# Optimization experiments

Measured on AMD Instinct MI355X. Metric: run time of the kernel, lower is better.

The kernel has to match this reference:

```python
import math
import jax, jax.numpy as jnp
from jax import lax

D_MODEL = 1024
BATCH = 8
SEQ = 2048
DEPTH = 4

N_META = 16
N_MIXERS = 2
N_FOX = (DEPTH + 1) // 2
N_RWKV = DEPTH // 2
D_INNER = D_MODEL
FOX_HEAD_DIM = 64
FOX_HEADS = D_INNER // FOX_HEAD_DIM
Q_BLOCK = 128
FOX_IN = 4 * D_INNER + FOX_HEADS
RWKV_HEAD = 64
RWKV_HEADS = D_INNER // RWKV_HEAD
LORA_W = 64
LORA_A = 64
RWKV_IN = 4 * D_INNER + LORA_W + LORA_A
NORM_EPS = 1e-6
GN_EPS = 64e-5
DECAY_SCALE = math.exp(-0.5)


def _rmsnorm(x, g):
    xf = x.astype(jnp.float32)
    y = xf * lax.rsqrt(jnp.mean(xf * xf, axis=-1, keepdims=True) + NORM_EPS)
    return (y * g.astype(jnp.float32)).astype(x.dtype)


def _heads(t, n_heads, head_dim):
    B, L, _ = t.shape
    return t.reshape(B, L, n_heads, head_dim).transpose(0, 2, 1, 3)


def _fox_mixer(u, w_in, b_f, w_out):
    B, L, _ = u.shape
    p = u @ w_in
    q, k, v, gate, f_logit = jnp.split(p, [D_INNER, 2 * D_INNER, 3 * D_INNER, 4 * D_INNER], axis=-1)
    q = _heads(q, FOX_HEADS, FOX_HEAD_DIM) * (FOX_HEAD_DIM ** -0.5)
    k = _heads(k, FOX_HEADS, FOX_HEAD_DIM)
    v = _heads(v, FOX_HEADS, FOX_HEAD_DIM)
    log_f = jax.nn.log_sigmoid((f_logit + b_f).astype(jnp.float32))
    cum = jnp.cumsum(log_f, axis=1).transpose(0, 2, 1)
    outs = []
    for start in range(0, L, Q_BLOCK):
        stop = min(start + Q_BLOCK, L)
        logits = jnp.einsum('bhqd,bhkd->bhqk', q[:, :, start:stop], k[:, :, :stop]).astype(jnp.float32)
        logits = logits + cum[:, :, start:stop, None] - cum[:, :, None, :stop]
        causal = jnp.arange(stop)[None, :] <= jnp.arange(start, stop)[:, None]
        logits = jnp.where(causal, logits, -jnp.inf)
        prob = jax.nn.softmax(logits, axis=-1).astype(v.dtype)
        outs.append(jnp.einsum('bhqk,bhkd->bhqd', prob, v[:, :, :stop]))
    o = jnp.concatenate(outs, axis=2).transpose(0, 2, 1, 3).reshape(B, L, D_INNER)
    return (o * jax.nn.silu(gate)) @ w_out


def _wkv7_scan(r, decay, k, v, a_vec, b_vec):
    B, L, H, N = r.shape

    def step(S, inp):
        r_t, w_t, k_t, v_t, a_t, b_t = inp
        sa = jnp.einsum('bhvk,bhk->bhv', S, a_t)
        S = S * w_t[:, :, None, :] + sa[..., None] * b_t[:, :, None, :] + v_t[..., None] * k_t[:, :, None, :]
        return S, jnp.einsum('bhvk,bhk->bhv', S, r_t)

    seq = tuple(jnp.moveaxis(t, 1, 0) for t in (r, decay, k, v, a_vec, b_vec))
    S0 = jnp.zeros((B, H, N, N), jnp.float32)
    _, y = lax.scan(step, S0, seq)
    return jnp.moveaxis(y, 0, 1)


def _rwkv7_mixer(u, w_in, mu, w0, w_up, a0, a_up, k_k, k_a, r_k, ln_w, ln_b, w_out):
    B, L, _ = u.shape
    f32 = jnp.float32
    p = u @ w_in
    p_prev = jnp.pad(p, ((0, 0), (1, 0), (0, 0)))[:, :L]
    p = p + (p_prev - p) * mu
    r, k, v, gate, wd, ad = jnp.split(
        p, [D_INNER, 2 * D_INNER, 3 * D_INNER, 4 * D_INNER, 4 * D_INNER + LORA_W], axis=-1)
    w_log = (w0 + jnp.tanh(wd) @ w_up).astype(f32)
    decay = jnp.exp(-DECAY_SCALE * jax.nn.sigmoid(w_log))
    a = jax.nn.sigmoid((a0 + ad @ a_up).astype(f32))
    r = r.astype(f32)
    k = k.astype(f32)
    v = v.astype(f32)
    hs = lambda t: t.reshape(B, L, RWKV_HEADS, RWKV_HEAD)
    kk = hs(k * k_k.astype(f32))
    kk = kk / jnp.maximum(jnp.linalg.norm(kk, axis=-1, keepdims=True), 1e-12)
    k = k * (1.0 + (a - 1.0) * k_a.astype(f32))
    r_h, k_h, v_h = hs(r), hs(k), hs(v)
    y = _wkv7_scan(r_h, hs(decay), k_h, v_h, -kk, kk * hs(a))
    mean = jnp.mean(y, axis=-1, keepdims=True)
    var = jnp.mean(jnp.square(y - mean), axis=-1, keepdims=True)
    y = (y - mean) * lax.rsqrt(var + GN_EPS)
    y = y * ln_w.astype(f32).reshape(RWKV_HEADS, RWKV_HEAD) + ln_b.astype(f32).reshape(RWKV_HEADS, RWKV_HEAD)
    bonus = jnp.sum(r_h * k_h * r_k.astype(f32), axis=-1, keepdims=True) * v_h
    y = (y + bonus).reshape(B, L, D_INNER).astype(u.dtype)
    return (y * jax.nn.silu(gate)) @ w_out


def setup_inputs(seed: int = 0) -> dict:
    key = jax.random.key(seed)
    ks = jax.random.split(key, 20)
    f32 = jnp.float32
    D = D_MODEL
    nrm = lambda kk, shape, s: jax.random.normal(kk, shape, f32) * s
    return {
        'x': nrm(ks[0], (BATCH, SEQ, D), 1.0),
        'meta_tokens': nrm(ks[1], (N_META, D), 1.0),
        'norm_pre': 1.0 + nrm(ks[2], (DEPTH, D), 0.02),
        'norm_post': 1.0 + nrm(ks[3], (DEPTH, D), 0.02),
        'fox_w_in': nrm(ks[4], (N_FOX, D, FOX_IN), D ** -0.5),
        'fox_b_f': jax.random.uniform(ks[5], (N_FOX, FOX_HEADS), f32, 1.0, 5.0),
        'fox_w_out': nrm(ks[6], (N_FOX, D_INNER, D), D_INNER ** -0.5),
        'rwkv_w_in': nrm(ks[7], (N_RWKV, D, RWKV_IN), D ** -0.5),
        'rwkv_mu': jax.random.uniform(ks[8], (N_RWKV, RWKV_IN), f32, 0.0, 1.0),
        'rwkv_w0': -0.5 + nrm(ks[9], (N_RWKV, D_INNER), 0.5),
        'rwkv_w_up': nrm(ks[10], (N_RWKV, LORA_W, D_INNER), 0.5 * LORA_W ** -0.5),
        'rwkv_a0': nrm(ks[11], (N_RWKV, D_INNER), 0.1),
        'rwkv_a_up': nrm(ks[12], (N_RWKV, LORA_A, D_INNER), 0.5 * LORA_A ** -0.5),
        'rwkv_k_k': 0.85 + nrm(ks[13], (N_RWKV, D_INNER), 0.05),
        'rwkv_k_a': 1.0 + nrm(ks[14], (N_RWKV, D_INNER), 0.05),
        'rwkv_r_k': nrm(ks[15], (N_RWKV, RWKV_HEADS, RWKV_HEAD), 0.1),
        'rwkv_ln_w': 1.0 + nrm(ks[16], (N_RWKV, D_INNER), 0.02),
        'rwkv_ln_b': nrm(ks[17], (N_RWKV, D_INNER), 0.02),
        'rwkv_w_out': nrm(ks[18], (N_RWKV, D_INNER, D), D_INNER ** -0.5),
    }


def reference(x, meta_tokens, norm_pre, norm_post, fox_w_in, fox_b_f, fox_w_out,
              rwkv_w_in, rwkv_mu, rwkv_w0, rwkv_w_up, rwkv_a0, rwkv_a_up, rwkv_k_k,
              rwkv_k_a, rwkv_r_k, rwkv_ln_w, rwkv_ln_b, rwkv_w_out):
    B = x.shape[0]
    meta = jnp.broadcast_to(meta_tokens[None].astype(x.dtype), (B, N_META, D_MODEL))
    h = jnp.concatenate([meta, x], axis=1)
    for i in range(DEPTH):
        j = i // N_MIXERS
        u = _rmsnorm(h, norm_pre[i])
        if i % N_MIXERS == 0:
            m = _fox_mixer(u, fox_w_in[j], fox_b_f[j], fox_w_out[j])
        else:
            m = _rwkv7_mixer(u, rwkv_w_in[j], rwkv_mu[j], rwkv_w0[j], rwkv_w_up[j], rwkv_a0[j],
                             rwkv_a_up[j], rwkv_k_k[j], rwkv_k_a[j], rwkv_r_k[j], rwkv_ln_w[j],
                             rwkv_ln_b[j], rwkv_w_out[j])
        h = h + _rmsnorm(m, norm_post[i])
    return h[:, N_META:]
```

## Files before the change

### kernel.hip

```cpp
#include <hip/hip_runtime.h>
#include <hip/hip_cooperative_groups.h>
#include <cstdio>
#include <cstdint>
namespace cg = cooperative_groups;
__device__ __forceinline__ int opaque_tid() { int t = threadIdx.x; asm volatile("" : "+v"(t)); return t; }
__device__ __forceinline__ int opaque_bid() { int t = blockIdx.x; asm volatile("" : "+s"(t)); return t; }
__device__ __forceinline__ int opaque_grid() { int t = gridDim.x; asm volatile("" : "+s"(t)); return t; }
namespace pg8 {
#define PG8_LAS __attribute__((address_space(3)))
typedef unsigned short bf16_t;
typedef short bf16x8 __attribute__((ext_vector_type(8)));
typedef float f32x4 __attribute__((ext_vector_type(4)));
typedef unsigned u32x4 __attribute__((ext_vector_type(4)));
constexpr int BM = 256, BK = 64, HALF = 128, HTB = HALF * BK * 2  , STAGE_BYTES = 8 * HTB, NXCD = 8, WGM = 8;

__host__ __device__ __forceinline__ int lds_byte(int r, int c) { const int st = (r >> 4) * 2 + (c >> 5), rr = r & 15, cc = c & 31, ob = rr * 64 + cc * 2; return st * 1024 + (ob ^ (((ob >> 9) & 1) << 5)); }
__host__ __device__ __forceinline__ void stage_rc(int b, int& R, int& C) { const int st = b / 1024, sb = b % 1024, swz = sb ^ (((sb >> 9) & 1) << 5); R = (st >> 1) * 16 + swz / 64; C = (st & 1) * 32 + (swz % 64) / 2; }
__host__ __device__ __forceinline__ int perm32(int rho) { const int n = rho >> 4, i = rho & 15; return 8 * (i >> 2) + 4 * n + (i & 3); }

struct Unit { int pm, pn; };
struct Gemm { const bf16_t* A; const bf16_t* Bt; int M, N, K; };

struct StaticOrder {
    int nM, nN, nwg, G, c;
    __host__ __device__ void init(int M, int N, int G_, int c_) { nM = M / BM; nN = N / BM; nwg = nM * nN; G = G_; c = c_; }
    __host__ __device__ bool next(int i, Unit& u) const {
        const long L = (long)i * G + c; if (L >= nwg) return false;
        int wgid = (int)L; { const int q = nwg / NXCD, r = nwg % NXCD, xcd = wgid % NXCD, off = wgid / NXCD; wgid = (xcd < r ? xcd * (q + 1) : r * (q + 1) + (xcd - r) * q) + off; }
        const int nig = WGM * nN, gid = wgid / nig, fm = gid * WGM, gsz = (nM - fm) < WGM ? (nM - fm) : WGM;
        u.pm = fm + ((wgid % nig) % gsz); u.pn = (wgid % nig) / gsz; return true;
    }
    __device__ __forceinline__ void a_ready(const Unit&) const {}
    __device__ __forceinline__ void done(const Unit&) const {}
};

__device__ __forceinline__ unsigned cvt_pk_bf16(float lo, float hi) { unsigned r; asm volatile("v_cvt_pk_bf16_f32 %0, %1, %2" : "=v"(r) : "v"(lo), "v"(hi)); return r; }
typedef float f32x2 __attribute__((ext_vector_type(2)));
typedef __bf16 bf16x2_t __attribute__((ext_vector_type(2)));
__device__ __forceinline__ unsigned pk2(float lo, float hi) { f32x2 v = {lo, hi}; bf16x2_t b = __builtin_convertvector(v, bf16x2_t); return __builtin_bit_cast(unsigned, b); }
struct EpiP {
    static constexpr bool PERM = true, AFTER_DRAIN = false;
    bf16_t* P; bf16_t* PL; float qscale; int qcols;
    __device__ __forceinline__ void operator()(const f32x4 (&acc)[2][2][4][2], const Unit& u, int wr, int wc, int fr, int fq) const {
        const int row0 = u.pm * BM + wr * 64 + fr; const int colt = u.pn * BM;
        bf16_t* base; int ldc, c0;
        if (colt < 4096) { base = P; ldc = 4096; c0 = colt; } else { base = PL; ldc = 256; c0 = colt - 4096; }
        const float sc = (colt < qcols) ? qscale : 1.f;
        const int col0 = c0 + wc * 32 + 8 * fq;
#pragma unroll
        for (int ai = 0; ai < 2; ++ai)
#pragma unroll
            for (int m = 0; m < 4; ++m) { bf16_t* rowp = base + (size_t)(row0 + ai * HALF + m * 16) * ldc + col0;
#pragma unroll
                for (int bj = 0; bj < 2; ++bj) { const f32x4 v0 = acc[ai][bj][m][0] * sc, v1 = acc[ai][bj][m][1] * sc;
                    u32x4 w; w.x = pk2(v0[0], v0[1]); w.y = pk2(v0[2], v0[3]); w.z = pk2(v1[0], v1[1]); w.w = pk2(v1[2], v1[3]);
                    *(u32x4*)(rowp + bj * HALF) = w; } }
    }
};
struct EpiF32 {
    static constexpr bool PERM = false, AFTER_DRAIN = false;
    float* O; int ldc;
    __device__ __forceinline__ void operator()(const f32x4 (&acc)[2][2][4][2], const Unit& u, int wr, int wc, int fr, int fq) const {
        const int row0 = u.pm * BM + wr * 64 + fr; const int col0 = u.pn * BM + wc * 32 + 4 * fq;
#pragma unroll
        for (int ai = 0; ai < 2; ++ai)
#pragma unroll
            for (int m = 0; m < 4; ++m) { float* rowp = O + (size_t)(row0 + ai * HALF + m * 16) * ldc + col0;
#pragma unroll
                for (int bj = 0; bj < 2; ++bj)
#pragma unroll
                    for (int n = 0; n < 2; ++n) *(f32x4*)(rowp + bj * HALF + n * 16) = acc[ai][bj][m][n]; }
    }
};
template <class Epi, class Sched, bool ALIGN_EPI = false, bool SP2 = false>
__device__ __forceinline__ void gemm_phase(PG8_LAS unsigned char* lds, const Gemm g, const Sched& S, const Epi& E) {
    const int tid = opaque_tid(), wid = __builtin_amdgcn_readfirstlane(tid >> 6), lane = tid & 63, wr = wid >> 2, wc = wid & 3, fr = lane & 15, fq = lane >> 4;
    const int K = g.K, nt = K / BK;
    unsigned voffA[2], voffB[2];
#pragma unroll
    for (int i = 0; i < 2; ++i) { int R, C; stage_rc(tid * 16 + i * 8192, R, C); const int Rb = Epi::PERM ? ((R & ~31) + perm32(R & 31)) : R;
        voffA[i] = (unsigned)(R * K + C) * 2u; voffB[i] = (unsigned)(Rb * K + C) * 2u; }
    const size_t kstep = (size_t)(BK * 2);
    const size_t hstep = (size_t)HALF * K * 2;
    const size_t tstep = 2 * hstep;
    const unsigned ldsw = (unsigned)wid * 1024u;
    const int aoff = lds_byte(wr * 64 + fr, fq * 8), boff = lds_byte(wc * 32 + fr, fq * 8);
#define PG8_SA(b, h) (((b) * 2 + (h)) * HTB)
#define PG8_SB(b, h) ((4 + (b) * 2 + (h)) * HTB)
#define PG8_STAGE(bufoff, gbase, voff) do { _Pragma("unroll") for (int _i = 0; _i < 2; ++_i) \
        __builtin_amdgcn_global_load_lds((const unsigned*)((const char*)(gbase) + (voff)[_i]), (PG8_LAS unsigned*)(lds + (bufoff) + ldsw + _i * 8192), 16, 0, 0); } while (0)
#define PG8_LDA(dst, b, h) do { _Pragma("unroll") for (int m = 0; m < 4; ++m) _Pragma("unroll") for (int k = 0; k < 2; ++k) dst[m][k] = *(const PG8_LAS bf16x8*)(lds + PG8_SA(b, h) + aoff + m * 2048 + k * 1024); } while (0)
#define PG8_LDB(dst, b, h) do { _Pragma("unroll") for (int n = 0; n < 2; ++n) _Pragma("unroll") for (int k = 0; k < 2; ++k) dst[n][k] = *(const PG8_LAS bf16x8*)(lds + PG8_SB(b, h) + boff + n * 2048 + k * 1024); } while (0)
#define PG8_MMA(ai, bj, At, Bt) do { __builtin_amdgcn_s_setprio(1); _Pragma("unroll") for (int m = 0; m < 4; ++m) _Pragma("unroll") for (int n = 0; n < 2; ++n) _Pragma("unroll") for (int k = 0; k < 2; ++k) \
        acc[ai][bj][m][n] = __builtin_amdgcn_mfma_f32_16x16x32_bf16(Bt[n][k], At[m][k], acc[ai][bj][m][n], 0, 0, 0); __builtin_amdgcn_s_setprio(0); } while (0)
#define PG8_WAIT_V(n) asm volatile("s_waitcnt vmcnt(" #n ")" ::: "memory")
#define PG8_WAIT_L(n) asm volatile("s_waitcnt lgkmcnt(" #n ")" ::: "memory")
#define PG8_BAR __builtin_amdgcn_s_barrier()
#define PG8_SCHED __builtin_amdgcn_sched_barrier(0)
    Unit cur, nxt; int ui = 0;
    if (!S.next(0, cur)) return;
    f32x4 acc[2][2][4][2];
#pragma unroll
    for (int a = 0; a < 2; ++a)
#pragma unroll
        for (int b = 0; b < 2; ++b)
#pragma unroll
            for (int m = 0; m < 4; ++m)
#pragma unroll
                for (int n = 0; n < 2; ++n) acc[a][b][m][n] = (f32x4){0.f, 0.f, 0.f, 0.f};
    bf16x8 At[4][2], B0[2][2], B1[2][2];
    const char* cA = (const char*)g.A + (size_t)cur.pm * tstep; const char* cB = (const char*)g.Bt + (size_t)cur.pn * tstep;
    S.a_ready(cur);
    if constexpr (SP2) {
        PG8_STAGE(PG8_SB(0, 0), cB, voffB); PG8_STAGE(PG8_SB(0, 1), cB + hstep, voffB); PG8_STAGE(PG8_SA(0, 0), cA, voffA); PG8_STAGE(PG8_SA(0, 1), cA + hstep, voffA);
        if (wr == 1) PG8_BAR;
        PG8_WAIT_V(2); PG8_BAR;
        PG8_STAGE(PG8_SB(1, 0), cB + kstep, voffB); PG8_STAGE(PG8_SA(1, 0), cA + kstep, voffA); PG8_STAGE(PG8_SB(1, 1), cB + hstep + kstep, voffB);
        PG8_WAIT_V(6); PG8_BAR;
    } else {
        PG8_STAGE(PG8_SB(0, 0), cB, voffB); PG8_STAGE(PG8_SA(0, 0), cA, voffA); PG8_STAGE(PG8_SB(0, 1), cB + hstep, voffB); PG8_STAGE(PG8_SA(0, 1), cA + hstep, voffA);
        if (wr == 1) PG8_BAR;
        PG8_WAIT_V(4); PG8_BAR;
        PG8_STAGE(PG8_SB(1, 0), cB + kstep, voffB); PG8_STAGE(PG8_SA(1, 0), cA + kstep, voffA); PG8_STAGE(PG8_SB(1, 1), cB + hstep + kstep, voffB);
        PG8_WAIT_V(6); PG8_BAR;
    }
    for (;;) {
        const bool has_next = S.next(ui + 1, nxt);
        const char* nA = has_next ? (const char*)g.A + (size_t)nxt.pm * tstep : cA; const char* nB = has_next ? (const char*)g.Bt + (size_t)nxt.pn * tstep : cB;
        for (int t = 0; t < nt; t += 2) {
            const bool last = (t == nt - 2);
            const char* a1 = cA + (size_t)(t + 1) * kstep;
            const char* a2 = last ? nA : cA + (size_t)(t + 2) * kstep; const char* b2 = last ? nB : cB + (size_t)(t + 2) * kstep;
            const char* a3 = a2 + kstep; const char* b3 = b2 + kstep;
            if (last && has_next) S.a_ready(nxt);
            if constexpr (SP2) {
            PG8_LDB(B0, 0, 0); PG8_LDB(B1, 0, 1); PG8_SCHED; PG8_LDA(At, 0, 0); PG8_STAGE(PG8_SA(1, 1), a1 + hstep, voffA);
            PG8_WAIT_V(8); PG8_WAIT_L(0); PG8_BAR; PG8_MMA(0, 0, At, B0); PG8_MMA(0, 1, At, B1); PG8_BAR; PG8_SCHED;
            PG8_LDA(At, 0, 1); PG8_STAGE(PG8_SB(0, 0), b2, voffB); PG8_STAGE(PG8_SB(0, 1), b2 + hstep, voffB); PG8_STAGE(PG8_SA(0, 0), a2, voffA);
            PG8_WAIT_V(8); PG8_WAIT_L(0); PG8_BAR; PG8_MMA(1, 0, At, B0); PG8_MMA(1, 1, At, B1); PG8_BAR; PG8_SCHED;
            PG8_LDB(B0, 1, 0); PG8_LDB(B1, 1, 1); PG8_SCHED; PG8_LDA(At, 1, 0); PG8_STAGE(PG8_SA(0, 1), a2 + hstep, voffA);
            PG8_WAIT_V(8); PG8_WAIT_L(0); PG8_BAR; PG8_MMA(0, 0, At, B0); PG8_MMA(0, 1, At, B1); PG8_BAR; PG8_SCHED;
            PG8_LDA(At, 1, 1); PG8_STAGE(PG8_SB(1, 0), b3, voffB); PG8_STAGE(PG8_SB(1, 1), b3 + hstep, voffB); PG8_STAGE(PG8_SA(1, 0), a3, voffA);
            PG8_WAIT_V(8); PG8_WAIT_L(0); PG8_BAR; PG8_MMA(1, 0, At, B0); PG8_MMA(1, 1, At, B1); PG8_BAR; PG8_SCHED;
            } else {
            PG8_LDB(B0, 0, 0); PG8_SCHED; PG8_LDA(At, 0, 0); PG8_STAGE(PG8_SA(1, 1), a1 + hstep, voffA);
            PG8_WAIT_L(8); PG8_BAR; PG8_WAIT_L(0); PG8_MMA(0, 0, At, B0); PG8_BAR; PG8_SCHED;
            PG8_LDB(B1, 0, 1); PG8_STAGE(PG8_SB(0, 0), b2, voffB);
            PG8_BAR; PG8_WAIT_L(0); PG8_MMA(0, 1, At, B1); PG8_BAR;
            PG8_LDA(At, 0, 1); PG8_STAGE(PG8_SA(0, 0), a2, voffA);
            PG8_BAR; PG8_WAIT_L(0); PG8_MMA(1, 0, At, B0); PG8_BAR; PG8_SCHED;
            PG8_STAGE(PG8_SB(0, 1), b2 + hstep, voffB);
            PG8_WAIT_V(6); PG8_BAR; PG8_MMA(1, 1, At, B1); PG8_BAR;
            PG8_LDB(B0, 1, 0); PG8_SCHED; PG8_LDA(At, 1, 0); PG8_STAGE(PG8_SA(0, 1), a2 + hstep, voffA);
            PG8_WAIT_L(8); PG8_BAR; PG8_WAIT_L(0); PG8_MMA(0, 0, At, B0); PG8_BAR; PG8_SCHED;
// ... 229 lines not shown
        const bf16_t* vg = kg + 1024;
        const float* cgp = CUM + (rowb + (tid & 63)) * 16 + h;
        u32x4 kreg = *(const u32x4*)kg, vreg = *(const u32x4*)vg; float creg = (tid < 64) ? cgp[0] : 0.f;
#define STORE_TILE(buf) do { *(LAS u32x4*)(Ks + (buf) * 4608 + kr * 72 + kc * 8) = kreg; \
        LAS bf16_t* vt_ = Vt + (buf) * 4608 + (kc * 8) * 72 + kr; \
        vt_[0 * 72] = (bf16_t)(vreg.x & 0xffffu); vt_[1 * 72] = (bf16_t)(vreg.x >> 16); vt_[2 * 72] = (bf16_t)(vreg.y & 0xffffu); vt_[3 * 72] = (bf16_t)(vreg.y >> 16); \
        vt_[4 * 72] = (bf16_t)(vreg.z & 0xffffu); vt_[5 * 72] = (bf16_t)(vreg.z >> 16); vt_[6 * 72] = (bf16_t)(vreg.w & 0xffffu); vt_[7 * 72] = (bf16_t)(vreg.w >> 16); \
        if (tid < 64) cks[(buf) * 64 + tid] = creg; } while (0)
        STORE_TILE(0);
        __syncthreads();
        float m_run = -INFINITY, l_run = 0.f;
        f32x16 o0, o1;
#pragma unroll
        for (int r = 0; r < 16; ++r) { o0[r] = 0.f; o1[r] = 0.f; }
        for (int j = 0; j < NT; ++j) {
            const int buf = j & 1;
            if (j + 1 < NT) { kreg = *(const u32x4*)(kg + (size_t)(j + 1) * 64 * 4096); vreg = *(const u32x4*)(vg + (size_t)(j + 1) * 64 * 4096); if (tid < 64) creg = cgp[(size_t)(j + 1) * 64 * 16]; }
            if (active && j <= jmax) {
                const LAS bf16_t* Kb = Ks + buf * 4608; const LAS bf16_t* Vb = Vt + buf * 4608; const LAS float* cb = cks + buf * 64;
                f32x16 p0, p1;
#pragma unroll
                for (int i = 0; i < 4; ++i) { const f32x4 c0 = *(const LAS f32x4*)(cb + 8 * i + 4 * hi), c1 = *(const LAS f32x4*)(cb + 32 + 8 * i + 4 * hi);
#pragma unroll
                    for (int e = 0; e < 4; ++e) { p0[4 * i + e] = -c0[e]; p1[4 * i + e] = -c1[e]; } }
#pragma unroll
                for (int d0 = 0; d0 < 4; ++d0) {
                    const bf16x8 a0 = *(const LAS bf16x8*)(Kb + r32 * 72 + d0 * 16 + hi * 8), a1 = *(const LAS bf16x8*)(Kb + (32 + r32) * 72 + d0 * 16 + hi * 8);
                    p0 = __builtin_amdgcn_mfma_f32_32x32x16_bf16(a0, qr[d0], p0, 0, 0, 0); p1 = __builtin_amdgcn_mfma_f32_32x32x16_bf16(a1, qr[d0], p1, 0, 0, 0);
                }
                if (64 * j + 63 > qw0) {
                    const int qpos = qw0 + r32;
#pragma unroll
                    for (int r = 0; r < 16; ++r) { const int kv = 64 * j + (r & 3) + 8 * (r >> 2) + 4 * hi; if (kv > qpos) p0[r] = -INFINITY; if (kv + 32 > qpos) p1[r] = -INFINITY; }
                }
                float mx = fmaxf(p0[0], p1[0]);
#pragma unroll
                for (int r = 1; r < 16; ++r) mx = fmaxf(mx, fmaxf(p0[r], p1[r]));
                mx = fmaxf(mx, __shfl_xor(mx, 32));
                const float m_new = fmaxf(m_run, mx);
                const float alpha = __builtin_amdgcn_exp2f(m_run - m_new);
                m_run = m_new;
                float sum = 0.f;
#pragma unroll
                for (int r = 0; r < 16; ++r) { p0[r] = __builtin_amdgcn_exp2f(p0[r] - m_new); p1[r] = __builtin_amdgcn_exp2f(p1[r] - m_new); sum += p0[r] + p1[r]; }
                l_run = l_run * alpha + sum;
#pragma unroll
                for (int r = 0; r < 16; ++r) { o0[r] *= alpha; o1[r] *= alpha; }
#pragma unroll
                for (int c = 0; c < 4; ++c) {
                    u32x4 pw;
                    if (c < 2) { pw.x = pk2(p0[8 * c + 0], p0[8 * c + 1]); pw.y = pk2(p0[8 * c + 2], p0[8 * c + 3]); pw.z = pk2(p0[8 * c + 4], p0[8 * c + 5]); pw.w = pk2(p0[8 * c + 6], p0[8 * c + 7]); }
                    else { const int c2 = c - 2; pw.x = pk2(p1[8 * c2 + 0], p1[8 * c2 + 1]); pw.y = pk2(p1[8 * c2 + 2], p1[8 * c2 + 3]); pw.z = pk2(p1[8 * c2 + 4], p1[8 * c2 + 5]); pw.w = pk2(p1[8 * c2 + 6], p1[8 * c2 + 7]); }
                    const bf16x8 pf = __builtin_bit_cast(bf16x8, pw);
                    {   const s16x4 lo = *(const LAS s16x4*)(Vb + r32 * 72 + 16 * c + 4 * hi), h4 = *(const LAS s16x4*)(Vb + r32 * 72 + 16 * c + 4 * hi + 8);
                        const bf16x8 vf = (bf16x8){lo[0], lo[1], lo[2], lo[3], h4[0], h4[1], h4[2], h4[3]};
                        o0 = __builtin_amdgcn_mfma_f32_32x32x16_bf16(vf, pf, o0, 0, 0, 0); }
                    {   const s16x4 lo = *(const LAS s16x4*)(Vb + (32 + r32) * 72 + 16 * c + 4 * hi), h4 = *(const LAS s16x4*)(Vb + (32 + r32) * 72 + 16 * c + 4 * hi + 8);
                        const bf16x8 vf = (bf16x8){lo[0], lo[1], lo[2], lo[3], h4[0], h4[1], h4[2], h4[3]};
                        o1 = __builtin_amdgcn_mfma_f32_32x32x16_bf16(vf, pf, o1, 0, 0, 0); }
                }
            }
            if (j + 1 < NT) STORE_TILE(buf ^ 1);
            __syncthreads();
        }
#undef STORE_TILE
        if (active) {
            const float l = l_run + __shfl_xor(l_run, 32); const float inv = 1.f / l;
            const size_t row = rowb + qw0 + r32;
#pragma unroll
            for (int dh = 0; dh < 2; ++dh)
#pragma unroll
                for (int i = 0; i < 4; ++i) {
                    const int dcol = h * 64 + 32 * dh + 8 * i + 4 * hi;
                    const u32x2 gw_ = *(const u32x2*)(P + row * 4096 + 3072 + dcol);
                    const float g0 = bflo(gw_.x), g1 = bfhi(gw_.x), g2 = bflo(gw_.y), g3 = bfhi(gw_.y);
                    const float a0 = (dh ? o1[4 * i + 0] : o0[4 * i + 0]) * inv, a1 = (dh ? o1[4 * i + 1] : o0[4 * i + 1]) * inv, a2 = (dh ? o1[4 * i + 2] : o0[4 * i + 2]) * inv, a3 = (dh ? o1[4 * i + 3] : o0[4 * i + 3]) * inv;
                    u32x2 w; w.x = pk2(a0 * g0 * sigmoidf_(g0), a1 * g1 * sigmoidf_(g1)); w.y = pk2(a2 * g2 * sigmoidf_(g2), a3 * g3 * sigmoidf_(g3));
                    *(u32x2*)(OG + row * 1024 + dcol) = w;
                }
        }
    }
}

__device__ __forceinline__ void phase_lora(const Params& p, LAS unsigned char* lds, int jr) {
    const int tid = opaque_tid();
    LAS float* tw = (LAS float*)lds;
    LAS float* ad = tw + 1024;
    const bf16_t* PL = (const bf16_t*)(p.ws + WS_PL);
    bf16_t* LD = (bf16_t*)(p.ws + WS_LD); bf16_t* AA = (bf16_t*)(p.ws + WS_AA);
    const float* mu = p.rwkv_mu + (size_t)jr * RWKV_IN + 4096;
    const float* w_up = p.rwkv_w_up + (size_t)jr * 64 * 1024; const float* a_up = p.rwkv_a_up + (size_t)jr * 64 * 1024;
    const int c0 = tid, c1 = tid + 512;
    const float w00 = p.rwkv_w0[jr * 1024 + c0], w01 = p.rwkv_w0[jr * 1024 + c1], a00 = p.rwkv_a0[jr * 1024 + c0], a01 = p.rwkv_a0[jr * 1024 + c1];
    const int st = tid >> 5, scq = tid & 31;
    const f32x4 mu4 = *(const f32x4*)(mu + 4 * scq);
    for (int tile = BID; tile < MROWS / 16; tile += GRD) {
        const int m0 = tile * 16;
        {   const int row = m0 + st, tpos = row % LP;
            const u32x2 cw = *(const u32x2*)(PL + (size_t)row * 256 + 4 * scq);
            u32x2 pw = (u32x2){0u, 0u}; if (tpos > 0) pw = *(const u32x2*)(PL + (size_t)(row - 1) * 256 + 4 * scq);
            float cv[4] = {bflo(cw.x), bfhi(cw.x), bflo(cw.y), bfhi(cw.y)}, pv[4] = {bflo(pw.x), bfhi(pw.x), bflo(pw.y), bfhi(pw.y)};
#pragma unroll
            for (int e = 0; e < 4; ++e) { const int c = 4 * scq + e; const float val = cv[e] + (pv[e] - cv[e]) * mu4[e];
                if (c < 64) tw[c * 16 + st] = tanhf(val); else ad[(c - 64) * 16 + st] = val; }
        }
        __syncthreads();
        float wa0[16], wa1[16], aa0[16], aa1[16];
#pragma unroll
        for (int t = 0; t < 16; ++t) { wa0[t] = 0.f; wa1[t] = 0.f; aa0[t] = 0.f; aa1[t] = 0.f; }
#pragma unroll 2
        for (int j = 0; j < 64; ++j) {
            const float wu0 = w_up[j * 1024 + c0], wu1 = w_up[j * 1024 + c1], au0 = a_up[j * 1024 + c0], au1 = a_up[j * 1024 + c1];
#pragma unroll
            for (int q = 0; q < 4; ++q) { const f32x4 t4 = *(const LAS f32x4*)(tw + j * 16 + 4 * q), a4 = *(const LAS f32x4*)(ad + j * 16 + 4 * q);
#pragma unroll
                for (int e = 0; e < 4; ++e) { wa0[4 * q + e] += t4[e] * wu0; wa1[4 * q + e] += t4[e] * wu1; aa0[4 * q + e] += a4[e] * au0; aa1[4 * q + e] += a4[e] * au1; } }
        }
#pragma unroll
        for (int t = 0; t < 16; ++t) { const size_t row = (size_t)(m0 + t);
            LD[row * 1024 + c0] = (bf16_t)(pk2(-DECAY_SCALE * LOG2E * sigmoidf_(w00 + wa0[t]), 0.f) & 0xffffu);
            LD[row * 1024 + c1] = (bf16_t)(pk2(-DECAY_SCALE * LOG2E * sigmoidf_(w01 + wa1[t]), 0.f) & 0xffffu);
            AA[row * 1024 + c0] = (bf16_t)(pk2(sigmoidf_(a00 + aa0[t]), 0.f) & 0xffffu);
            AA[row * 1024 + c1] = (bf16_t)(pk2(sigmoidf_(a01 + aa1[t]), 0.f) & 0xffffu); }
        __syncthreads();
    }
}

__device__ __forceinline__ void phase_scan(const Params& p, LAS unsigned char* lds, int jr) {
    const int tid = opaque_tid(), lane = tid & 63, wid = __builtin_amdgcn_readfirstlane(tid >> 6);
    LAS float* vec = (LAS float*)lds;
    LAS float* ypart = vec + 2 * 6144;
    const bf16_t* P = (const bf16_t*)(p.ws + WS_C);
    const bf16_t* LD = (const bf16_t*)(p.ws + WS_LD); const bf16_t* AA = (const bf16_t*)(p.ws + WS_AA);
    bf16_t* Y = (bf16_t*)(p.ws + WS_B);
    constexpr int NCH = 130;
    const int ht = tid & 255, ds = ht >> 4, kq = lane & 15, rl = lane >> 4;
    for (int u = BID; u < 256; u += GRD) {
        const int bh = u >> 1, half = u & 1, b = bh >> 4, h = bh & 15;
        const int kcol = h * 64 + 4 * kq;
        const float* mu = p.rwkv_mu + (size_t)jr * RWKV_IN;
        f32x4 mur, muk, muv, kk4, ka4;
        u32x2 rw, kw, vw, rp, kp_, vp, lw, aw;
        if (wid >= 4) { mur = *(const f32x4*)(mu + kcol); muk = *(const f32x4*)(mu + 1024 + kcol); muv = *(const f32x4*)(mu + 2048 + kcol);
            kk4 = *(const f32x4*)(p.rwkv_k_k + jr * 1024 + kcol); ka4 = *(const f32x4*)(p.rwkv_k_a + jr * 1024 + kcol); }
#define SC_LOADRAW(ch) do { const int t_ = (ch) * 16 + ds; const size_t row_ = (size_t)b * LP + t_; const bf16_t* pr_ = P + row_ * 4096 + kcol; \
        rw = *(const u32x2*)pr_; kw = *(const u32x2*)(pr_ + 1024); vw = *(const u32x2*)(pr_ + 2048); \
        rp = (u32x2){0u, 0u}; kp_ = rp; vp = rp; \
        if (t_ > 0) { rp = *(const u32x2*)(pr_ - 4096); kp_ = *(const u32x2*)(pr_ - 4096 + 1024); vp = *(const u32x2*)(pr_ - 4096 + 2048); } \
        lw = *(const u32x2*)(LD + row_ * 1024 + kcol); aw = *(const u32x2*)(AA + row_ * 1024 + kcol); } while (0)
#define SC_DERIVE(buf) do { \
        const f32x4 rc = {bflo(rw.x), bfhi(rw.x), bflo(rw.y), bfhi(rw.y)}, kc_ = {bflo(kw.x), bfhi(kw.x), bflo(kw.y), bfhi(kw.y)}, vc = {bflo(vw.x), bfhi(vw.x), bflo(vw.y), bfhi(vw.y)}; \
        const f32x4 rpv = {bflo(rp.x), bfhi(rp.x), bflo(rp.y), bfhi(rp.y)}, kpv = {bflo(kp_.x), bfhi(kp_.x), bflo(kp_.y), bfhi(kp_.y)}, vpv = {bflo(vp.x), bfhi(vp.x), bflo(vp.y), bfhi(vp.y)}; \
        const f32x4 ldv = {bflo(lw.x), bfhi(lw.x), bflo(lw.y), bfhi(lw.y)}, av = {bflo(aw.x), bfhi(aw.x), bflo(aw.y), bfhi(aw.y)}; \
        const f32x4 rlp = rc + (rpv - rc) * mur, klp = kc_ + (kpv - kc_) * muk, vlp = vc + (vpv - vc) * muv; \
        const f32x4 kkv = klp * kk4; \
        float ss = (kkv[0] * kkv[0] + kkv[1] * kkv[1]) + (kkv[2] * kkv[2] + kkv[3] * kkv[3]); \
        ss = red16(ss); \
        const float inv = 1.f / fmaxf(sqrtf(ss), 1e-12f); \
        const f32x4 kkn = kkv * inv; \
        const f32x4 kpr = klp * (1.f + (av - 1.f) * ka4); \
        f32x4 wv; wv[0] = __builtin_amdgcn_exp2f(ldv[0]); wv[1] = __builtin_amdgcn_exp2f(ldv[1]); wv[2] = __builtin_amdgcn_exp2f(ldv[2]); wv[3] = __builtin_amdgcn_exp2f(ldv[3]); \
        LAS float* vs = vec + (buf) * 6144 + ds * 384 + 4 * kq; \
        *(LAS f32x4*)(vs) = wv; *(LAS f32x4*)(vs + 64) = -kkn; *(LAS f32x4*)(vs + 128) = kkn * av; *(LAS f32x4*)(vs + 192) = kpr; *(LAS f32x4*)(vs + 256) = rlp; *(LAS f32x4*)(vs + 320) = vlp; } while (0)
#define SC_YREDUCE(chunk, buf) do { \
        _Pragma("unroll") for (int j_ = 0; j_ < 8; ++j_) { const int idx_ = ht + 256 * j_; \
            const f32x4 x_ = *(const LAS f32x4*)(ypart + (buf) * 8192 + idx_ * 4); \
            float pa_ = x_[0] + x_[2], pb_ = x_[1] + x_[3]; \
            pa_ += dppf<0xB1>(pa_); pb_ += dppf<0xB1>(pb_); pa_ += dppf<0x4E>(pa_); pb_ += dppf<0x4E>(pb_); pa_ += dppf<0x141>(pa_); pb_ += dppf<0x141>(pb_); \
            if ((ht & 7) == 0) { const int g_ = idx_ >> 3, s_ = g_ >> 4, cw_ = (g_ >> 2) & 3, rl_ = g_ & 3; \
                *(unsigned*)(Y + ((size_t)b * LP + (chunk) * 16 + s_) * 1024 + h * 64 + 32 * half + 8 * cw_ + 2 * rl_) = pk2(pa_, pb_); } } } while (0)
        if (wid >= 4) { SC_LOADRAW(0); SC_DERIVE(0); SC_LOADRAW(1); }
        __syncthreads();
        f32x4 SA = {0.f, 0.f, 0.f, 0.f}, SB = {0.f, 0.f, 0.f, 0.f};
        if (wid < 4) __builtin_amdgcn_s_setprio(2);
        for (int ch = 0; ch < NCH; ++ch) {
            const int buf = ch & 1;
            if (wid < 4) {
                const LAS float* vb = vec + buf * 6144 + 4 * kq;
                const LAS float* vvp = vec + buf * 6144 + 320 + 32 * half + 8 * wid + 2 * rl;
                LAS float* yp = ypart + buf * 8192 + (wid * 64 + lane) * 2;
                f32x4 w4 = *(const LAS f32x4*)(vb), a4 = *(const LAS f32x4*)(vb + 64), b4 = *(const LAS f32x4*)(vb + 128), k4 = *(const LAS f32x4*)(vb + 192), r4 = *(const LAS f32x4*)(vb + 256);
                f32x2 vv = *(const LAS f32x2*)(vvp);
#pragma unroll
                for (int s = 0; s < 16; ++s) {
                    f32x4 nw = w4, na = a4, nb = b4, nk = k4, nr = r4; f32x2 nv = vv;
                    if (s < 15) { nw = *(const LAS f32x4*)(vb + (s + 1) * 384); na = *(const LAS f32x4*)(vb + (s + 1) * 384 + 64); nb = *(const LAS f32x4*)(vb + (s + 1) * 384 + 128);
                        nk = *(const LAS f32x4*)(vb + (s + 1) * 384 + 192); nr = *(const LAS f32x4*)(vb + (s + 1) * 384 + 256); nv = *(const LAS f32x2*)(vvp + (s + 1) * 384); }
                    float saA = __builtin_fmaf(SA[3], a4[3], __builtin_fmaf(SA[2], a4[2], __builtin_fmaf(SA[1], a4[1], SA[0] * a4[0])));
                    float saB = __builtin_fmaf(SB[3], a4[3], __builtin_fmaf(SB[2], a4[2], __builtin_fmaf(SB[1], a4[1], SB[0] * a4[0])));
                    saA += dppf<0xB1>(saA); saB += dppf<0xB1>(saB); saA += dppf<0x4E>(saA); saB += dppf<0x4E>(saB);
                    saA += dppf<0x141>(saA); saB += dppf<0x141>(saB); saA += dppf<0x140>(saA); saB += dppf<0x140>(saB);
                    SA = SA * w4 + vv[0] * k4 + saA * b4; SB = SB * w4 + vv[1] * k4 + saB * b4;
                    const float yA = __builtin_fmaf(SA[3], r4[3], __builtin_fmaf(SA[2], r4[2], __builtin_fmaf(SA[1], r4[1], SA[0] * r4[0])));
                    const float yB = __builtin_fmaf(SB[3], r4[3], __builtin_fmaf(SB[2], r4[2], __builtin_fmaf(SB[1], r4[1], SB[0] * r4[0])));
                    *(LAS f32x2*)(yp + s * 512) = (f32x2){yA, yB};
                    w4 = nw; a4 = na; b4 = nb; k4 = nk; r4 = nr; vv = nv;
                }
            } else {
                if (ch + 1 < NCH) SC_DERIVE(buf ^ 1);
                if (ch + 2 < NCH) SC_LOADRAW(ch + 2);
                if (ch > 0) SC_YREDUCE(ch - 1, buf ^ 1);
            }
            __syncthreads();
        }
        if (wid < 4) __builtin_amdgcn_s_setprio(0);
        else SC_YREDUCE(NCH - 1, (NCH - 1) & 1);
        __syncthreads();
// ... 54 lines not shown
#define XCD_BAR_WORDS 3456
#define XB_SPIN_CAP (1u << 18)

__device__ __forceinline__ unsigned xb_ld(unsigned* p)              { return __hip_atomic_load(p, __ATOMIC_RELAXED, __HIP_MEMORY_SCOPE_AGENT); }
__device__ __forceinline__ unsigned xb_add(unsigned* p, unsigned v) { return __hip_atomic_fetch_add(p, v, __ATOMIC_RELAXED, __HIP_MEMORY_SCOPE_AGENT); }
__device__ __forceinline__ unsigned xb_xcc_id() { return (unsigned)__builtin_amdgcn_s_getreg((3 << 11) | 20) & 0xFu; }
#define XB_SPIN(cond, bar) do { unsigned _sp = 0; while (cond) { __builtin_amdgcn_s_sleep(1); \
    if ((++_sp & 255u) == 0u) { if (xb_ld(&(bar)[XB_TMO])) break; if (_sp > XB_SPIN_CAP) { atomicAdd(&(bar)[XB_TMO], 1u); break; } } } } while (0)

struct XcdBarrier {
    unsigned* bar; unsigned x;
    volatile LAS unsigned* st;
};

__device__ __forceinline__ XcdBarrier xcd_barrier_post(unsigned* bar, volatile LAS unsigned* st) {
    XcdBarrier b; b.bar = bar; b.x = xb_xcc_id(); b.st = st;
    if (threadIdx.x == 0) (void)xb_add(&bar[XB_XCNT(b.x)], 1u);
    return b;
}
__device__ __forceinline__ void xcd_barrier_complete(unsigned* bar, unsigned x, unsigned& nloc, unsigned& nx) {
    const unsigned G = gridDim.x * gridDim.y * gridDim.z;
    unsigned sum, cnt, mine, sp = 0u;
    for (;;) {
        sum = 0u; cnt = 0u; mine = 0u;
#pragma unroll
        for (unsigned j = 0; j < 16; ++j) { const unsigned c = xb_ld(&bar[XB_XCNT(j)]); sum += c; cnt += (c > 0u) ? 1u : 0u; mine = (j == x) ? c : mine; }
        if (sum == G) break;
        __builtin_amdgcn_s_sleep(1);
        if ((++sp & 255u) == 0u) { if (xb_ld(&bar[XB_TMO])) break; if (sp > XB_SPIN_CAP) { atomicAdd(&bar[XB_TMO], 1u); break; } }
    }
    nloc = mine > 0u ? mine : 1u; nx = cnt > 0u ? cnt : 1u;
}

__device__ __forceinline__ void xcd_barrier(const XcdBarrier& b) {
    asm volatile("s_waitcnt vmcnt(0)" ::: "memory");
    __syncthreads();
    if (threadIdx.x == 0) {
        unsigned* bar = b.bar;
        __builtin_amdgcn_s_waitcnt(0);
        unsigned nloc = b.st[0], nx = b.st[1];
        if (nloc == 0u) { xcd_barrier_complete(bar, b.x, nloc, nx); b.st[0] = nloc; b.st[1] = nx; }
        const unsigned old = xb_add(&bar[XB_XSUB(b.x)], 1u);
        const unsigned gen = old / nloc;
        if (old + 1u == (gen + 1u) * nloc) {
            __builtin_amdgcn_fence(__ATOMIC_RELEASE, "agent");
            asm volatile("s_waitcnt vmcnt(0)" ::: "memory");
            const unsigned og = xb_add(&bar[XB_TOP], 1u);
            const unsigned tg = og / nx;
            if (og + 1u == (tg + 1u) * nx) xb_add(&bar[XB_TOPGEN], 1u);
            else XB_SPIN(xb_ld(&bar[XB_TOPGEN]) == tg, bar);
            __builtin_amdgcn_fence(__ATOMIC_ACQUIRE, "agent");
            xb_add(&bar[XB_XGEN(b.x)], 1u);
            asm volatile("s_waitcnt vmcnt(0)" ::: "memory");
        } else {
            XB_SPIN(xb_ld(&bar[XB_XGEN(b.x)]) == gen, bar);
            __builtin_amdgcn_fence(__ATOMIC_ACQUIRE, "agent");
            asm volatile("s_waitcnt vmcnt(0)" ::: "memory");
        }
    }
    __syncthreads();
}

__global__ void __launch_bounds__(512, 2) fwd_megakernel(Params p) {
    extern __shared__ __attribute__((aligned(16))) unsigned char lds_raw[];
    LAS unsigned char* lds = (LAS unsigned char*)lds_raw;
    cg::grid_group grid = cg::this_grid();
    bf16_t* U = (bf16_t*)(p.ws + WS_B); bf16_t* WIN = (bf16_t*)(p.ws + WS_WIN); bf16_t* WOUT = (bf16_t*)(p.ws + WS_WOUT);
    bf16_t* P = (bf16_t*)(p.ws + WS_C); bf16_t* PL = (bf16_t*)(p.ws + WS_PL); float* MB = (float*)(p.ws + WS_C);
    volatile LAS unsigned* st = (volatile LAS unsigned*)(lds + LDS_BYTES - 64);
    if (threadIdx.x < 2) st[threadIdx.x] = 0u;
    __syncthreads();
    XcdBarrier bar = xcd_barrier_post((unsigned*)p.ws + 4096, st);
    phase_e<0>(p, lds, 0, -1);
    grid.sync();
#pragma unroll 1
    for (int layer = 0; layer < 4; ++layer) {
        const int jr = layer >> 1; const bool rw = (layer & 1) != 0;
        if (!rw) phase_cumsum(p, lds);
        {   pg8::Gemm g{U, WIN, MROWS, rw ? 4352 : 4096, 1024}; pg8::StaticOrder S; S.init(MROWS, rw ? 4352 : 4096, (int)GRD, (int)BID);
            pg8::EpiP E{P, PL, rw ? 1.f : 0.125f * LOG2E, rw ? 0 : 1024};
            pg8::gemm_phase<pg8::EpiP, pg8::StaticOrder, true, true>(lds, g, S, E); }
        xcd_barrier(bar);
        if (!rw) { phase_attn(p, lds); xcd_barrier(bar); }
        else { phase_lora(p, lds, jr); xcd_barrier(bar); phase_scan(p, lds, jr); xcd_barrier(bar); phase_r4(p, jr); xcd_barrier(bar); }
        {   pg8::Gemm g{rw ? (const bf16_t*)(p.ws + WS_LD) : (const bf16_t*)(p.ws + WS_B), WOUT, MROWS, 1024, 1024}; pg8::StaticOrder S; S.init(MROWS, 1024, (int)GRD, (int)BID);
            pg8::EpiF32 E{MB, 1024};
            pg8::gemm_phase<pg8::EpiF32, pg8::StaticOrder, true, true>(lds, g, S, E); }
        xcd_barrier(bar);
        phase_e<1>(p, lds, layer < 3 ? layer + 1 : -1, layer);
        if (layer < 3) xcd_barrier(bar);
    }
}

extern "C" void kernel_launch(void* const* d_in, const int* in_sizes, int n_in, void* d_out, int out_size, void* d_ws, size_t ws_size, hipStream_t stream) {
    static int grid_blocks = 0;
    if (grid_blocks == 0) {
        if (n_in != 19 || ws_size < WS_END) { fprintf(stderr, "kernel_launch: unexpected inputs (n_in %d, ws %zu)\n", n_in, ws_size); grid_blocks = -1; return; }
        int dev = 0, cus = 0, per_cu = 0;
        hipGetDevice(&dev); hipDeviceGetAttribute(&cus, hipDeviceAttributeMultiprocessorCount, dev);
        if (hipFuncSetAttribute((const void*)fwd_megakernel, hipFuncAttributeMaxDynamicSharedMemorySize, LDS_BYTES) != hipSuccess) { fprintf(stderr, "kernel_launch: hipFuncSetAttribute failed\n"); grid_blocks = -1; return; }
        if (hipOccupancyMaxActiveBlocksPerMultiprocessor(&per_cu, (const void*)fwd_megakernel, 512, LDS_BYTES) != hipSuccess || per_cu < 1) { fprintf(stderr, "kernel_launch: occupancy query failed (%d)\n", per_cu); (void)hipGetLastError(); grid_blocks = -1; return; }
        grid_blocks = cus * (per_cu > 1 ? 1 : per_cu);
    }
    if (grid_blocks < 0) return;
    if (hipMemsetAsync(d_ws, 0, 65536, stream) != hipSuccess) { fprintf(stderr, "kernel_launch: memset failed\n"); return; }
    Params p{};
    const float** f = (const float**)&p;
    for (int i = 0; i < 19; ++i) f[i] = (const float*)d_in[i];
    p.out = (float*)d_out; p.ws = (unsigned char*)d_ws;
    void* args[] = {&p};
    hipError_t e = hipLaunchCooperativeKernel((const void*)fwd_megakernel, dim3(grid_blocks), dim3(512), args, LDS_BYTES, stream);
    if (e != hipSuccess) fprintf(stderr, "cooperative launch failed: %s (grid %d)\n", hipGetErrorString(e), grid_blocks);
}
```

Baseline: 2.605 ms.

## Run RWKV LoRA up-projection on the MFMA GEMM path with fused sigmoid epilogue

Replaces the scalar FP32 LoRA phase with a prep pass that packs the mixed and tanh'd LoRA inputs into a bf16 K=256 A matrix and the w_up/a_up weights into a block-diagonal B matrix, with the biases folded in through a constant-one column (split into hi/lo bf16 parts). The existing MFMA GEMM then computes both outputs, and a new epilogue applies the sigmoid and decay scaling and writes LD and AA. The aim is to move the FMA-bound LoRA work onto matrix cores. The cost is an extra prep phase and barrier, zero-padded K that wastes work, and bf16 rounding of the LoRA inputs and weights.

```diff
diff --git a/kernel.hip b/kernel.hip
--- a/kernel.hip
+++ b/kernel.hip
@@ -70,6 +70,26 @@
                 for (int bj = 0; bj < 2; ++bj)
 #pragma unroll
                     for (int n = 0; n < 2; ++n) *(f32x4*)(rowp + bj * HALF + n * 16) = acc[ai][bj][m][n]; }
+    }
+};
+
+struct EpiLora {
+    static constexpr bool PERM = true, AFTER_DRAIN = false;
+    bf16_t* LD; bf16_t* AA;
+    __device__ __forceinline__ void operator()(const f32x4 (&acc)[2][2][4][2], const Unit& u, int wr, int wc, int fr, int fq) const {
+        const int row0 = u.pm * BM + wr * 64 + fr; const int colt = u.pn * BM; const int t = colt >> 10;
+        const int cbase = (colt & 1023) + wc * 32 + 8 * fq;
+        bf16_t* base = t ? AA : LD; const float sc = t ? 1.f : -0.6065306597126334f * 1.4426950408889634f;
+#pragma unroll
+        for (int ai = 0; ai < 2; ++ai)
+#pragma unroll
+            for (int m = 0; m < 4; ++m) { bf16_t* rowp = base + (size_t)(row0 + ai * HALF + m * 16) * 1024 + cbase;
+#pragma unroll
+                for (int bj = 0; bj < 2; ++bj) { f32x4 v0 = acc[ai][bj][m][0], v1 = acc[ai][bj][m][1];
+#pragma unroll
+                    for (int e = 0; e < 4; ++e) { v0[e] = sc * __builtin_amdgcn_rcpf(1.f + __builtin_amdgcn_exp2f(-1.4426950408889634f * v0[e])); v1[e] = sc * __builtin_amdgcn_rcpf(1.f + __builtin_amdgcn_exp2f(-1.4426950408889634f * v1[e])); }
+                    u32x4 w; w.x = pk2(v0[0], v0[1]); w.y = pk2(v0[2], v0[3]); w.z = pk2(v1[0], v1[1]); w.w = pk2(v1[2], v1[3]);
+                    *(u32x4*)(rowp + bj * HALF) = w; __builtin_amdgcn_sched_barrier(0); } }
     }
 };
 template <class Epi, class Sched, bool ALIGN_EPI = false, bool SP2 = false>
@@ -465,47 +485,43 @@
     }
 }
 
-__device__ __forceinline__ void phase_lora(const Params& p, LAS unsigned char* lds, int jr) {
-    const int tid = opaque_tid();
-    LAS float* tw = (LAS float*)lds;
-    LAS float* ad = tw + 1024;
+__device__ __forceinline__ void phase_lora_prep(const Params& p, int jr) {
+    const int tid = opaque_tid(); const int gt = BID * 512 + tid, NTH = GRD * 512;
     const bf16_t* PL = (const bf16_t*)(p.ws + WS_PL);
-    bf16_t* LD = (bf16_t*)(p.ws + WS_LD); bf16_t* AA = (bf16_t*)(p.ws + WS_AA);
+    bf16_t* A = (bf16_t*)(p.ws + WS_WIN); bf16_t* Bt = (bf16_t*)(p.ws + WS_CUM);
     const float* mu = p.rwkv_mu + (size_t)jr * RWKV_IN + 4096;
     const float* w_up = p.rwkv_w_up + (size_t)jr * 64 * 1024; const float* a_up = p.rwkv_a_up + (size_t)jr * 64 * 1024;
-    const int c0 = tid, c1 = tid + 512;
-    const float w00 = p.rwkv_w0[jr * 1024 + c0], w01 = p.rwkv_w0[jr * 1024 + c1], a00 = p.rwkv_a0[jr * 1024 + c0], a01 = p.rwkv_a0[jr * 1024 + c1];
-    const int st = tid >> 5, scq = tid & 31;
-    const f32x4 mu4 = *(const f32x4*)(mu + 4 * scq);
-    for (int tile = BID; tile < MROWS / 16; tile += GRD) {
-        const int m0 = tile * 16;
-        {   const int row = m0 + st, tpos = row % LP;
-            const u32x2 cw = *(const u32x2*)(PL + (size_t)row * 256 + 4 * scq);
-            u32x2 pw = (u32x2){0u, 0u}; if (tpos > 0) pw = *(const u32x2*)(PL + (size_t)(row - 1) * 256 + 4 * scq);
-            float cv[4] = {bflo(cw.x), bfhi(cw.x), bflo(cw.y), bfhi(cw.y)}, pv[4] = {bflo(pw.x), bfhi(pw.x), bflo(pw.y), bfhi(pw.y)};
-#pragma unroll
-            for (int e = 0; e < 4; ++e) { const int c = 4 * scq + e; const float val = cv[e] + (pv[e] - cv[e]) * mu4[e];
-                if (c < 64) tw[c * 16 + st] = tanhf(val); else ad[(c - 64) * 16 + st] = val; }
-        }
-        __syncthreads();
-        float wa0[16], wa1[16], aa0[16], aa1[16];
-#pragma unroll
-        for (int t = 0; t < 16; ++t) { wa0[t] = 0.f; wa1[t] = 0.f; aa0[t] = 0.f; aa1[t] = 0.f; }
-#pragma unroll 2
-        for (int j = 0; j < 64; ++j) {
-            const float wu0 = w_up[j * 1024 + c0], wu1 = w_up[j * 1024 + c1], au0 = a_up[j * 1024 + c0], au1 = a_up[j * 1024 + c1];
-#pragma unroll
-            for (int q = 0; q < 4; ++q) { const f32x4 t4 = *(const LAS f32x4*)(tw + j * 16 + 4 * q), a4 = *(const LAS f32x4*)(ad + j * 16 + 4 * q);
-#pragma unroll
-                for (int e = 0; e < 4; ++e) { wa0[4 * q + e] += t4[e] * wu0; wa1[4 * q + e] += t4[e] * wu1; aa0[4 * q + e] += a4[e] * au0; aa1[4 * q + e] += a4[e] * au1; } }
-        }
-#pragma unroll
-        for (int t = 0; t < 16; ++t) { const size_t row = (size_t)(m0 + t);
-            LD[row * 1024 + c0] = (bf16_t)(pk2(-DECAY_SCALE * LOG2E * sigmoidf_(w00 + wa0[t]), 0.f) & 0xffffu);
-            LD[row * 1024 + c1] = (bf16_t)(pk2(-DECAY_SCALE * LOG2E * sigmoidf_(w01 + wa1[t]), 0.f) & 0xffffu);
-            AA[row * 1024 + c0] = (bf16_t)(pk2(sigmoidf_(a00 + aa0[t]), 0.f) & 0xffffu);
-            AA[row * 1024 + c1] = (bf16_t)(pk2(sigmoidf_(a01 + aa1[t]), 0.f) & 0xffffu); }
-        __syncthreads();
+    for (int it = gt; it < MROWS * 32; it += NTH) {
+        const int row = it >> 5, cg8 = it & 31;
+        u32x4 o = (u32x4){0u, 0u, 0u, 0u};
+        if (cg8 < 16) {
+            const int tpos = row % LP;
+            const u32x4 cw = *(const u32x4*)(PL + (size_t)row * 256 + 8 * cg8);
+            u32x4 pw = (u32x4){0u, 0u, 0u, 0u}; if (tpos > 0) pw = *(const u32x4*)(PL + (size_t)(row - 1) * 256 + 8 * cg8);
+            const f32x4 m0 = *(const f32x4*)(mu + 8 * cg8), m1 = *(const f32x4*)(mu + 8 * cg8 + 4);
+            float v[8];
+            v[0] = bflo(cw.x) + (bflo(pw.x) - bflo(cw.x)) * m0[0]; v[1] = bfhi(cw.x) + (bfhi(pw.x) - bfhi(cw.x)) * m0[1];
+            v[2] = bflo(cw.y) + (bflo(pw.y) - bflo(cw.y)) * m0[2]; v[3] = bfhi(cw.y) + (bfhi(pw.y) - bfhi(cw.y)) * m0[3];
+            v[4] = bflo(cw.z) + (bflo(pw.z) - bflo(cw.z)) * m1[0]; v[5] = bfhi(cw.z) + (bfhi(pw.z) - bfhi(cw.z)) * m1[1];
+            v[6] = bflo(cw.w) + (bflo(pw.w) - bflo(cw.w)) * m1[2]; v[7] = bfhi(cw.w) + (bfhi(pw.w) - bfhi(cw.w)) * m1[3];
+            if (cg8 < 8) {
+#pragma unroll
+                for (int e = 0; e < 8; ++e) v[e] = tanhf(v[e]);
+            }
+            o.x = pk2(v[0], v[1]); o.y = pk2(v[2], v[3]); o.z = pk2(v[4], v[5]); o.w = pk2(v[6], v[7]);
+        }
+        if (cg8 == 16) o.x = 0x3F803F80u;
+        *(u32x4*)(A + (size_t)row * 256 + 8 * cg8) = o;
+    }
+    for (int it = gt; it < 2048 * 32; it += NTH) {
+        const int n = it & 2047, kg = it >> 11;
+        u32x4 o = (u32x4){0u, 0u, 0u, 0u};
+        const float* src = nullptr;
+        if (n < 1024 && kg < 8) src = w_up + (size_t)(8 * kg) * 1024 + n;
+        else if (n >= 1024 && kg >= 8 && kg < 16) src = a_up + (size_t)(8 * (kg - 8)) * 1024 + (n - 1024);
+        if (src) { o.x = pk2(src[0], src[1024]); o.y = pk2(src[2048], src[3072]); o.z = pk2(src[4096], src[5120]); o.w = pk2(src[6144], src[7168]); }
+        if (kg == 16) { const float bz = (n < 1024) ? p.rwkv_w0[jr * 1024 + n] : p.rwkv_a0[jr * 1024 + n - 1024]; const float bh = bfhi(pk2(0.f, bz)); o.x = pk2(bh, bz - bh); }
+        *(u32x4*)(Bt + (size_t)n * 256 + 8 * kg) = o;
     }
 }
 
@@ -726,7 +742,12 @@
             pg8::gemm_phase<pg8::EpiP, pg8::StaticOrder, true, true>(lds, g, S, E); }
         xcd_barrier(bar);
         if (!rw) { phase_attn(p, lds); xcd_barrier(bar); }
-        else { phase_lora(p, lds, jr); xcd_barrier(bar); phase_scan(p, lds, jr); xcd_barrier(bar); phase_r4(p, jr); xcd_barrier(bar); }
+        else { phase_lora_prep(p, jr); xcd_barrier(bar);
+            {   int kl_ = 256; asm volatile("" : "+s"(kl_));
+                pg8::Gemm g{(const bf16_t*)(p.ws + WS_WIN), (const bf16_t*)(p.ws + WS_CUM), MROWS, 2048, kl_}; pg8::StaticOrder S; S.init(MROWS, 2048, (int)GRD, (int)BID);
+                pg8::EpiLora E{(bf16_t*)(p.ws + WS_LD), (bf16_t*)(p.ws + WS_AA)};
+                pg8::gemm_phase<pg8::EpiLora, pg8::StaticOrder, true, true>(lds, g, S, E); }
+            xcd_barrier(bar); phase_scan(p, lds, jr); xcd_barrier(bar); phase_r4(p, jr); xcd_barrier(bar); }
         {   pg8::Gemm g{rw ? (const bf16_t*)(p.ws + WS_LD) : (const bf16_t*)(p.ws + WS_B), WOUT, MROWS, 1024, 1024}; pg8::StaticOrder S; S.init(MROWS, 1024, (int)GRD, (int)BID);
             pg8::EpiF32 E{MB, 1024};
             pg8::gemm_phase<pg8::EpiF32, pg8::StaticOrder, true, true>(lds, g, S, E); }
```

Result: faster. 2.429 ms (-6.8%).
